# Performance work log

Measured on AMD Instinct MI355X. Metric: run time of the kernel, lower is better.

## Reference

```python
import math
import jax
import jax.numpy as jnp
from jax import lax
import numpy as np


D_MODEL = 1024
BATCH = 8
SEQ = 4096
DEPTH = 2

CHUNK = 64
N_BRANCH = 4
BRANCH_W = 512
SGU_BLOCK = 128
SGU_GROUPS = 4
SGU_GW = BRANCH_W // SGU_GROUPS
LRU_W = BRANCH_W
LRU_HEADS = 8
LRU_HD = LRU_W // LRU_HEADS
LRU_CONV = 4
LRU_C = 8.0
GDN_HEADS = 4
GDN_DK = 128
GDN_DV = 128
GDN_CONV = 4
POOL_WINDOWS = (2, 4, 8, 16)
POOL_GROUPS = 4
POOL_GW = BRANCH_W // POOL_GROUPS
D_FF = 2816
EPS = 1e-6
IN_SIZES = (BRANCH_W, BRANCH_W, LRU_W, LRU_W, GDN_HEADS * GDN_DK, GDN_HEADS * GDN_DK,
            GDN_HEADS * GDN_DV, GDN_HEADS * GDN_DV, GDN_HEADS, GDN_HEADS, BRANCH_W,
            N_BRANCH * D_MODEL)
P_IN = sum(IN_SIZES)


F32 = jnp.float32


def rms_norm(x, g):
    xf = x.astype(F32)
    y = xf * lax.rsqrt(jnp.mean(xf * xf, axis=-1, keepdims=True) + EPS)
    return (y * g.astype(F32)).astype(x.dtype)


def swiglu(h, wg, wu, wd):
    a = jnp.einsum('bsd,df->bsf', h, wg)
    b = jnp.einsum('bsd,df->bsf', h, wu)
    return jnp.einsum('bsf,fd->bsd', jax.nn.silu(a) * b, wd)


def causal_dwconv(x, w):
    K = w.shape[0]
    S = x.shape[1]
    xp = jnp.pad(x, ((0, 0), (K - 1, 0), (0, 0)))
    y = xp[:, 0:S] * w[0]
    for k in range(1, K):
        y = y + xp[:, k:k + S] * w[k]
    return y


def l2norm(t):
    return t * lax.rsqrt(jnp.sum(t * t, axis=-1, keepdims=True) + EPS)


def sgu_mixer(u, v, ln_g, ln_b, w_s, b_s):
    B, S, _ = u.shape
    u = jax.nn.gelu(u)
    vf = jax.nn.gelu(v).astype(F32)
    mu = jnp.mean(vf, axis=-1, keepdims=True)
    var = jnp.mean(jnp.square(vf - mu), axis=-1, keepdims=True)
    vn = (vf - mu) * lax.rsqrt(var + EPS) * ln_g.astype(F32) + ln_b.astype(F32)
    n = S // SGU_BLOCK
    vb = vn.reshape(B, n, SGU_BLOCK, SGU_GROUPS, SGU_GW)
    pos_chunk = jnp.arange(SGU_BLOCK) // CHUNK
    mask = pos_chunk[:, None] >= pos_chunk[None, :]
    w = jnp.where(mask[None], w_s.astype(F32), 0.0)
    mixed = jnp.einsum('gij,bnjgc->bnigc', w, vb) + b_s.astype(F32).T[None, None, :, :, None]
    return u * mixed.reshape(B, S, BRANCH_W).astype(u.dtype)


def rglru_mixer(xb, gate, conv_w, conv_b, wa, ba, wx, bx, lam):
    B, S, _ = xb.shape
    xc = (causal_dwconv(xb, conv_w) + conv_b).astype(F32)
    xh = xc.reshape(B, S, LRU_HEADS, LRU_HD)
    r = jax.nn.sigmoid(jnp.einsum('bshi,hij->bshj', xh, wa.astype(F32)).reshape(B, S, LRU_W) + ba.astype(F32))
    i = jax.nn.sigmoid(jnp.einsum('bshi,hij->bshj', xh, wx.astype(F32)).reshape(B, S, LRU_W) + bx.astype(F32))
    log_a = -LRU_C * r * jax.nn.softplus(-lam.astype(F32))
    a = jnp.exp(log_a)
    mult = jnp.sqrt(-jnp.expm1(2.0 * log_a))
    b = mult * (i * xc)

    def combine(left, right):
        a1, b1 = left
        a2, b2 = right
        return a1 * a2, a2 * b1 + b2

    _, h = lax.associative_scan(combine, (a, b), axis=1)
    return (h * jax.nn.gelu(gate.astype(F32))).astype(xb.dtype)


def gated_deltanet_mixer(q, k, v, z, beta_pre, alpha_pre, conv_w, a_log, dt_bias, norm_g):
    B, S, _ = q.shape
    H, C = GDN_HEADS, CHUNK
    n = S // C
    qkv = jax.nn.silu(causal_dwconv(jnp.concatenate([q, k, v], axis=-1), conv_w)).astype(F32)
    q, k, v = jnp.split(qkv, [H * GDN_DK, 2 * H * GDN_DK], axis=-1)
    q = l2norm(q.reshape(B, S, H, GDN_DK)) * (GDN_DK ** -0.5)
    k = l2norm(k.reshape(B, S, H, GDN_DK))
    v = v.reshape(B, S, H, GDN_DV)
    beta = jax.nn.sigmoid(beta_pre.astype(F32))
    g = -jnp.exp(a_log.astype(F32)) * jax.nn.softplus(alpha_pre.astype(F32) + dt_bias.astype(F32))

    def chunks(t):
        t = t.reshape((B, n, C, H) + t.shape[3:])
        return jnp.moveaxis(t, 3, 1)

    qc, kc, vc = chunks(q), chunks(k), chunks(v)
    bc, gc = chunks(beta), chunks(g)
    gcum = jnp.cumsum(gc, axis=-1)
    idx = jnp.arange(C)
    incl = idx[:, None] >= idx[None, :]
    strict = idx[:, None] > idx[None, :]
    decay = jnp.exp(jnp.where(incl, gcum[..., :, None] - gcum[..., None, :], -jnp.inf))
    kb = kc * bc[..., None]
    a_mat = jnp.where(strict, jnp.einsum('bhnid,bhnjd->bhnij', kb, kc) * decay, 0.0)
    eye = jnp.eye(C, dtype=F32)
    t_mat = lax.linalg.triangular_solve(eye + a_mat, jnp.broadcast_to(eye, a_mat.shape),
                                        left_side=True, lower=True, unit_diagonal=True)
    u = jnp.einsum('bhnij,bhnjd->bhnid', t_mat, vc * bc[..., None])
    w = jnp.einsum('bhnij,bhnjd->bhnid', t_mat, kb * jnp.exp(gcum)[..., None])
    attn = jnp.where(incl, jnp.einsum('bhnid,bhnjd->bhnij', qc, kc) * decay, 0.0)

    def step(state, inp):
        q_i, k_i, u_i, w_i, g_i, attn_i = inp
        v_new = u_i - jnp.einsum('bhcd,bhde->bhce', w_i, state)
        o = (jnp.einsum('bhcd,bhde->bhce', q_i * jnp.exp(g_i)[..., None], state)
             + jnp.einsum('bhij,bhje->bhie', attn_i, v_new))
        g_last = g_i[..., -1]
        state = (state * jnp.exp(g_last)[..., None, None]
                 + jnp.einsum('bhcd,bhce->bhde', k_i * jnp.exp(g_last[..., None] - g_i)[..., None], v_new))
        return state, o

    xs = tuple(jnp.moveaxis(t, 2, 0) for t in (qc, kc, u, w, gcum, attn))
    state0 = jnp.zeros((B, H, GDN_DK, GDN_DV), F32)
    _, o = lax.scan(step, state0, xs)
    o = jnp.transpose(o, (1, 0, 3, 2, 4)).reshape(B, S, H, GDN_DV)
    o = o * lax.rsqrt(jnp.mean(o * o, axis=-1, keepdims=True) + EPS) * norm_g.astype(F32)
    o = o * jax.nn.silu(z.astype(F32).reshape(B, S, H, GDN_DV))
    return o.reshape(B, S, H * GDN_DV).astype(z.dtype)


def pool_mixer(xd, w_pool, scale):
    B, S, _ = xd.shape
    xf = xd.astype(F32).reshape(B, S, POOL_GROUPS, POOL_GW)
    cs = jnp.cumsum(xf, axis=1)
    t = jnp.arange(S)
    outs = []
    for gi, win in enumerate(POOL_WINDOWS):
        c = cs[:, :, gi]
        prev = jnp.pad(c, ((0, 0), (win, 0), (0, 0)))[:, :S]
        cnt = jnp.minimum(t + 1, win).astype(F32)[None, :, None]
        outs.append((c - prev) / cnt - xf[:, :, gi])
    pooled = jnp.stack(outs, axis=2)
    y = jnp.einsum('bsgc,gcd->bsgd', pooled, w_pool.astype(F32)).reshape(B, S, BRANCH_W)
    return (y * scale.astype(F32)).astype(xd.dtype)


def setup_inputs(seed: int = 0) -> dict:
    key = jax.random.key(seed)
    ks = iter(jax.random.split(key, 40))
    L, D = DEPTH, D_MODEL

    def nrm(shape, scale):
        return jax.random.normal(next(ks), shape, F32) * scale

    def gain(shape):
        return 1.0 + 0.02 * jax.random.normal(next(ks), shape, F32)

    x = jax.random.normal(next(ks), (BATCH, SEQ, D), F32)
    ff1_norm = gain((L, D))
    ff1_wg = nrm((L, D, D_FF), D ** -0.5)
    ff1_wu = nrm((L, D, D_FF), D ** -0.5)
    ff1_wd = nrm((L, D_FF, D), D_FF ** -0.5)
    mix_norm = gain((L, D))
    w_in = nrm((L, D, P_IN), D ** -0.5)
    sgu_ln_g = gain((L, BRANCH_W))
    sgu_ln_b = nrm((L, BRANCH_W), 0.02)
    sgu_w = nrm((L, SGU_GROUPS, SGU_BLOCK, SGU_BLOCK), 0.5 * SGU_BLOCK ** -0.5)
    sgu_b = 1.0 + nrm((L, SGU_GROUPS, SGU_BLOCK), 0.1)
    lru_conv_w = nrm((L, LRU_CONV, LRU_W), LRU_CONV ** -0.5)
    lru_conv_b = nrm((L, LRU_W), 0.02)
    lru_wa = nrm((L, LRU_HEADS, LRU_HD, LRU_HD), LRU_HD ** -0.5)
    lru_ba = nrm((L, LRU_W), 0.02)
    lru_wx = nrm((L, LRU_HEADS, LRU_HD, LRU_HD), LRU_HD ** -0.5)
    lru_bx = nrm((L, LRU_W), 0.02)
    a_c = jax.random.uniform(next(ks), (L, LRU_W), F32, minval=0.9, maxval=0.999)
    a_base = a_c ** (1.0 / LRU_C)
    lru_lambda = jnp.log(a_base) - jnp.log1p(-a_base)
    gdn_conv_w = nrm((L, GDN_CONV, GDN_HEADS * (2 * GDN_DK + GDN_DV)), GDN_CONV ** -0.5)
    gdn_a_log = jnp.log(jax.random.uniform(next(ks), (L, GDN_HEADS), F32, minval=1.0, maxval=16.0))
    lo, hi = math.log(1e-3), math.log(1e-1)
    dt = jnp.exp(jax.random.uniform(next(ks), (L, GDN_HEADS), F32) * (hi - lo) + lo)
    gdn_dt_bias = dt + jnp.log(-jnp.expm1(-dt))
    gdn_norm_g = gain((L, GDN_DV))
    pool_w = nrm((L, POOL_GROUPS, POOL_GW, POOL_GW), POOL_GW ** -0.5)
    pool_scale = 1.0 + nrm((L, BRANCH_W), 0.1)
    w_branch = nrm((L, N_BRANCH, BRANCH_W, D), BRANCH_W ** -0.5)
    w_out = nrm((L, D, D), D ** -0.5)
    ff2_norm = gain((L, D))
    ff2_wg = nrm((L, D, D_FF), D ** -0.5)
    ff2_wu = nrm((L, D, D_FF), D ** -0.5)
    ff2_wd = nrm((L, D_FF, D), D_FF ** -0.5)
    final_norm = gain((D,))
    return {'x': x, 'ff1_norm': ff1_norm, 'ff1_wg': ff1_wg, 'ff1_wu': ff1_wu, 'ff1_wd': ff1_wd,
            'mix_norm': mix_norm, 'w_in': w_in, 'sgu_ln_g': sgu_ln_g, 'sgu_ln_b': sgu_ln_b,
            'sgu_w': sgu_w, 'sgu_b': sgu_b, 'lru_conv_w': lru_conv_w, 'lru_conv_b': lru_conv_b,
            'lru_wa': lru_wa, 'lru_ba': lru_ba, 'lru_wx': lru_wx, 'lru_bx': lru_bx,
            'lru_lambda': lru_lambda, 'gdn_conv_w': gdn_conv_w, 'gdn_a_log': gdn_a_log,
            'gdn_dt_bias': gdn_dt_bias, 'gdn_norm_g': gdn_norm_g, 'pool_w': pool_w,
            'pool_scale': pool_scale, 'w_branch': w_branch, 'w_out': w_out,
            'ff2_norm': ff2_norm, 'ff2_wg': ff2_wg, 'ff2_wu': ff2_wu, 'ff2_wd': ff2_wd,
            'final_norm': final_norm}


def reference(x, ff1_norm, ff1_wg, ff1_wu, ff1_wd, mix_norm, w_in, sgu_ln_g, sgu_ln_b,
              sgu_w, sgu_b, lru_conv_w, lru_conv_b, lru_wa, lru_ba, lru_wx, lru_bx,
              lru_lambda, gdn_conv_w, gdn_a_log, gdn_dt_bias, gdn_norm_g, pool_w,
              pool_scale, w_branch, w_out, ff2_norm, ff2_wg, ff2_wu, ff2_wd, final_norm):
    B, S, _ = x.shape
    split_at = np.cumsum(IN_SIZES)[:-1].tolist()
    for l in range(DEPTH):
        x = x + 0.5 * swiglu(rms_norm(x, ff1_norm[l]), ff1_wg[l], ff1_wu[l], ff1_wd[l])
        h = rms_norm(x, mix_norm[l])
        proj = jnp.einsum('bsd,dp->bsp', h, w_in[l])
        (a_u, a_v, b_x, b_g, c_q, c_k, c_v, c_z, c_beta, c_alpha, d_x,
         gate_pre) = jnp.split(proj, split_at, axis=-1)
        y_a = sgu_mixer(a_u, a_v, sgu_ln_g[l], sgu_ln_b[l], sgu_w[l], sgu_b[l])
        y_b = rglru_mixer(b_x, b_g, lru_conv_w[l], lru_conv_b[l], lru_wa[l], lru_ba[l],
                          lru_wx[l], lru_bx[l], lru_lambda[l])
        y_c = gated_deltanet_mixer(c_q, c_k, c_v, c_z, c_beta, c_alpha, gdn_conv_w[l],
                                   gdn_a_log[l], gdn_dt_bias[l], gdn_norm_g[l])
        y_d = pool_mixer(d_x, pool_w[l], pool_scale[l])
        ys = jnp.stack([y_a, y_b, y_c, y_d], axis=2)
        br = jnp.einsum('bsgc,gcd->bsgd', ys, w_branch[l])
        gates = jax.nn.sigmoid(gate_pre.astype(F32)).astype(x.dtype).reshape(B, S, N_BRANCH, D_MODEL)
        merged = jnp.sum(gates * br, axis=2)
# ... rest of the reference not shown
```

## Files before the change

### kernel.hip

```cpp
#include <hip/hip_runtime.h>
#include <hip/hip_cooperative_groups.h>
#include <cstdio>
namespace cg = cooperative_groups;

#ifndef MULTI_LAUNCH
#define MULTI_LAUNCH 0
#endif

#ifndef PH_MASK
#define PH_MASK 0xFFFFF
#endif
#define PHON(k) if constexpr ((PH_MASK >> (k)) & 1)
#define LAS __attribute__((address_space(3)))
typedef unsigned short bf16_t;
typedef short bf16x8 __attribute__((ext_vector_type(8)));
typedef short bf16x4 __attribute__((ext_vector_type(4)));
typedef float f32x4 __attribute__((ext_vector_type(4)));
typedef unsigned u32x4 __attribute__((ext_vector_type(4)));
typedef unsigned u32x2 __attribute__((ext_vector_type(2)));

constexpr int T = 32768, D = 1024, DFF = 2816, NSLAB = 2, TS = T / NSLAB, SEQ = 4096, PW = 8960, PIN = 8712;
constexpr int PC_AU = 0, PC_AV = 512, PC_BX = 1024, PC_BG = 1536, PC_CQ = 2048, PC_CK = 2560, PC_CV = 3072, PC_CZ = 3584, PC_DX = 4096, PC_GATE = 4608, PC_AB = 8704;
constexpr float EPS = 1e-6f;
constexpr int NTHR = 512;
// ... 690 lines not shown
#pragma unroll
        for (int e = 0; e < 16; ++e) { qkv[0][e] *= qn; qkv[1][e] *= kn; }
#pragma unroll
        for (int e = 0; e < 16; e += 2) { *(LAS unsigned*)(Ql + t * 136 + d0 + e) = cvt_pk_bf16(qkv[0][e], qkv[0][e + 1]); *(LAS unsigned*)(Kl + t * 136 + d0 + e) = cvt_pk_bf16(qkv[1][e], qkv[1][e + 1]); }
    }
    if (wid == 0) {
        const float al = AB[(size_t)(t0 + lane) * 8 + 4 + hh], be = AB[(size_t)(t0 + lane) * 8 + hh];
        float gv = -__expf(p.in[zz() + 19][l * 4 + hh]) * softplusf_(al + p.in[zz() + 20][l * 4 + hh]);
#pragma unroll
        for (int o = 1; o < 64; o <<= 1) { const float u = __shfl_up(gv, o); if (lane >= o) gv += u; }
        gc[lane] = gv; bt[lane] = sigmoidf_(be);
        if (lane == 63) edec[item] = __expf(gv);
    }
    __syncthreads();
    {
        const float bet = bt[t], gct = gc[t], eg = __expf(gct), ekd = __expf(gc[63] - gct);
#pragma unroll
        for (int e = 0; e < 16; ++e) { RHS[t * 260 + d0 + e] = qkv[2][e] * bet; RHS[t * 260 + 128 + d0 + e] = qkv[1][e] * bet * eg; }
        bf16_t* qdst = GQ + (size_t)(t0 + t) * 512 + hh * 128 + d0;
        u32x4 w0, w1;
        w0.x = cvt_pk_bf16(qkv[0][0] * eg, qkv[0][1] * eg); w0.y = cvt_pk_bf16(qkv[0][2] * eg, qkv[0][3] * eg); w0.z = cvt_pk_bf16(qkv[0][4] * eg, qkv[0][5] * eg); w0.w = cvt_pk_bf16(qkv[0][6] * eg, qkv[0][7] * eg);
        w1.x = cvt_pk_bf16(qkv[0][8] * eg, qkv[0][9] * eg); w1.y = cvt_pk_bf16(qkv[0][10] * eg, qkv[0][11] * eg); w1.z = cvt_pk_bf16(qkv[0][12] * eg, qkv[0][13] * eg); w1.w = cvt_pk_bf16(qkv[0][14] * eg, qkv[0][15] * eg);
        *(u32x4*)qdst = w0; *(u32x4*)(qdst + 8) = w1;
#pragma unroll
        for (int e = 0; e < 16; ++e) qkv[1][e] *= ekd;
    }
    {
        const int it = wid & 3, which = wid >> 2;
        LAS bf16_t* Xi = which ? Ql : Kl;
        bf16x8 af[4];
#pragma unroll
        for (int ks = 0; ks < 4; ++ks) af[ks] = *(const LAS bf16x8*)(Xi + (it * 16 + fr) * 136 + ks * 32 + fq * 8);
        const int i = it * 16 + fr; const float gci = gc[i], bti = bt[i];
#pragma unroll
        for (int jt = 0; jt < 4; ++jt) {
            f32x4 acc = (f32x4){0.f, 0.f, 0.f, 0.f};
#pragma unroll
            for (int ks = 0; ks < 4; ++ks) { const bf16x8 bf = *(const LAS bf16x8*)(Kl + (jt * 16 + fr) * 136 + ks * 32 + fq * 8); acc = __builtin_amdgcn_mfma_f32_16x16x32_bf16(bf, af[ks], acc, 0, 0, 0); }
            float v[4];
#pragma unroll
            for (int jj = 0; jj < 4; ++jj) { const int j = jt * 16 + fq * 4 + jj; const float dec = (i >= j) ? __expf(gci - gc[j]) : 0.f;
                v[jj] = which ? acc[jj] * dec : ((i > j) ? bti * acc[jj] * dec : 0.f); }
            if (which) { u32x2 o; o.x = cvt_pk_bf16(v[0], v[1]); o.y = cvt_pk_bf16(v[2], v[3]); *(u32x2*)(GA + (size_t)(t0 + i) * 256 + hh * 64 + jt * 16 + fq * 4) = o; }
            else *(LAS f32x4*)(Am + i * 64 + jt * 16 + fq * 4) = (f32x4){v[0], v[1], v[2], v[3]};
        }
    }
    __syncthreads();
    {
        LAS bf16_t* KDT = Ql;
#pragma unroll
        for (int e = 0; e < 16; ++e) KDT[(d0 + e) * 68 + t] = f2bf(qkv[1][e]);
    }
    if (tid < 256) {
        float x[64];
        int lz; asm volatile("v_mov_b32 %0, 0" : "=v"(lz));
        const LAS float* Amz = Am + lz;
#pragma unroll
        for (int i = 0; i < 64; ++i) x[i] = 0.f;
#pragma unroll
        for (int i = 0; i < 64; ++i) {
            float s = RHS[i * 260 + tid];
#pragma unroll
            for (int j4 = 0; j4 < (i + 3) / 4; ++j4) { const f32x4 a4 = *(const LAS f32x4*)(Amz + i * 64 + j4 * 4);
                s -= a4[0] * x[j4 * 4]; s -= a4[1] * x[j4 * 4 + 1]; s -= a4[2] * x[j4 * 4 + 2]; s -= a4[3] * x[j4 * 4 + 3]; }
            x[i] = s; RHS[i * 260 + tid] = s;
        }
    }
    __syncthreads();
    {
        const int seg = tid & 7;
        const LAS float* xr = RHS + t * 260 + seg * 32;
        bf16_t* dst = ((seg < 4) ? GU : GW) + (size_t)(t0 + t) * 512 + hh * 128 + (seg & 3) * 32;
#pragma unroll
        for (int q = 0; q < 4; ++q) { const f32x4 a = *(const LAS f32x4*)(xr + q * 8), b = *(const LAS f32x4*)(xr + q * 8 + 4);
            u32x4 w; w.x = cvt_pk_bf16(a[0], a[1]); w.y = cvt_pk_bf16(a[2], a[3]); w.z = cvt_pk_bf16(b[0], b[1]); w.w = cvt_pk_bf16(b[2], b[3]); *(u32x4*)(dst + q * 8) = w; }
        const LAS bf16_t* kr = Ql + (2 * t + (seg >> 2)) * 68 + (seg & 3) * 16;
        const u32x2 k0 = *(const LAS u32x2*)kr, k1 = *(const LAS u32x2*)(kr + 4), k2 = *(const LAS u32x2*)(kr + 8), k3 = *(const LAS u32x2*)(kr + 12);
        bf16_t* kdst = GK + (size_t)(t0 + t) * 512 + hh * 128 + seg * 16;
        *(u32x4*)kdst = (u32x4){k0.x, k0.y, k1.x, k1.y}; *(u32x4*)(kdst + 8) = (u32x4){k2.x, k2.y, k3.x, k3.y};
    }
    __syncthreads();
}

__device__ __forceinline__ void gdn_scan(LAS unsigned char* lds, const unsigned char* ws, float* oraw, const float* edec, int chain) {
    const int tid = ltid(), wid = __builtin_amdgcn_readfirstlane(tid >> 6), lane = tid & 63, fr = lane & 15, fq = lane >> 4;
    const int bl = chain >> 5, hh = (chain >> 3) & 3, es = chain & 7, e0 = es * 16;
    constexpr int BUF = 64512, O_W = 0, O_Q = 17408, O_KT = 34816, O_AT = 53248, O_U = 62464, O_PS = 2 * BUF, O_PV = 2 * BUF + 4096;
    const unsigned rb = (unsigned)(bl * 64) * 64u;
    const bool stager = (wid >= 2);
    int soff[10], doff[10];
    {
        const int sid = tid - 128;
#pragma unroll
        for (int s = 0; s < 10; ++s) {
            int idx = sid + 384 * s; if (idx >= 3712) idx -= 128;
            if (!stager) { soff[s] = 0; doff[s] = 0; }
            else if (idx < 1024) { const int row = idx >> 4, pc = idx & 15; soff[s] = (int)(WS_GDW + ((size_t)(rb + row) * 512 + hh * 128 + pc * 8) * 2); doff[s] = O_W + (row * 136 + pc * 8) * 2; }
            else if (idx < 2048) { const int i2 = idx - 1024, row = i2 >> 4, pc = i2 & 15; soff[s] = (int)(WS_GDQ + ((size_t)(rb + row) * 512 + hh * 128 + pc * 8) * 2); doff[s] = O_Q + (row * 136 + pc * 8) * 2; }
            else if (idx < 3072) { const int i2 = idx - 2048, row = i2 >> 4, pc = i2 & 15; soff[s] = (int)(WS_GDK + ((size_t)(rb + row) * 512 + hh * 128 + pc * 8) * 2); doff[s] = O_KT + ((2 * row + (pc >> 3)) * 72 + (pc & 7) * 8) * 2; }
            else if (idx < 3584) { const int i2 = idx - 3072, row = i2 >> 3, pc = i2 & 7; soff[s] = (int)(WS_GDA + ((size_t)(rb + row) * 256 + hh * 64 + pc * 8) * 2); doff[s] = O_AT + (row * 72 + pc * 8) * 2; }
            else { const int i2 = idx - 3584, row = i2 >> 1, pc = i2 & 1; soff[s] = (int)(WS_GDU + ((size_t)(rb + row) * 512 + hh * 128 + e0 + pc * 8) * 2); doff[s] = O_U + (row * 16 + pc * 8) * 2; }
        }
    }
    const unsigned step9 = (tid - 128 < 128) ? 32768u : 65536u;
#define SSTEP(s) ((s) < 8 ? 65536u : ((s) == 8 ? 32768u : step9))
    u32x4 stg[10];
    if (stager) {
#pragma unroll
        for (int s = 0; s < 10; ++s) stg[s] = *(const u32x4*)(ws + (unsigned)soff[s]);
#pragma unroll
        for (int s = 0; s < 10; ++s) *(LAS u32x4*)(lds + doff[s]) = stg[s];
#pragma unroll
        for (int s = 0; s < 10; ++s) stg[s] = *(const u32x4*)(ws + (unsigned)soff[s] + SSTEP(s));
    }
    if (wid == 1) {
#pragma unroll
        for (int kt = 0; kt < 4; ++kt) *(LAS u32x4*)(lds + O_PS + kt * 1024 + lane * 16) = (u32x4){0u, 0u, 0u, 0u};
    }
    const float dv = edec[bl * 256 + lane * 4 + hh];
    f32x4 Sacc[8];
#pragma unroll
    for (int d = 0; d < 8; ++d) Sacc[d] = (f32x4){0.f, 0.f, 0.f, 0.f};
    __syncthreads();
    for (int n = 0; n < 64; ++n) {
        const LAS unsigned char* B = lds + (n & 1) * BUF;
        const int t0 = (bl * 64 + n) * 64;
        f32x4 OS[4];
        bf16x8 vb[2];
        if (wid == 0) {
            f32x4 WS[4];
            bf16x8 sb[4];
#pragma unroll
            for (int kt = 0; kt < 4; ++kt) { u32x4 w; w.x = cvt_pk_bf16(Sacc[2 * kt][0], Sacc[2 * kt][1]); w.y = cvt_pk_bf16(Sacc[2 * kt][2], Sacc[2 * kt][3]);
                w.z = cvt_pk_bf16(Sacc[2 * kt + 1][0], Sacc[2 * kt + 1][1]); w.w = cvt_pk_bf16(Sacc[2 * kt + 1][2], Sacc[2 * kt + 1][3]); sb[kt] = __builtin_bit_cast(bf16x8, w); }
#pragma unroll
            for (int m = 0; m < 4; ++m) WS[m] = (f32x4){0.f, 0.f, 0.f, 0.f};
#pragma unroll
            for (int kt = 0; kt < 4; ++kt)
#pragma unroll
                for (int m = 0; m < 4; ++m) { const LAS unsigned char* wp = B + O_W + ((m * 16 + fr) * 136 + kt * 32 + fq * 4) * 2;
                    u32x4 wa; { const u32x2 lo = *(const LAS u32x2*)wp, hi = *(const LAS u32x2*)(wp + 32); wa.x = lo.x; wa.y = lo.y; wa.z = hi.x; wa.w = hi.y; }
                    WS[m] = __builtin_amdgcn_mfma_f32_16x16x32_bf16(__builtin_bit_cast(bf16x8, wa), sb[kt], WS[m], 0, 0, 0); }
#pragma unroll
            for (int m = 0; m < 4; ++m)
#pragma unroll
                for (int jj = 0; jj < 4; ++jj) WS[m][jj] = bf2f(*(const LAS bf16_t*)(B + O_U + ((m * 16 + fq * 4 + jj) * 16 + fr) * 2)) - WS[m][jj];
#pragma unroll
            for (int kc = 0; kc < 2; ++kc) { u32x4 w; w.x = cvt_pk_bf16(WS[2 * kc][0], WS[2 * kc][1]); w.y = cvt_pk_bf16(WS[2 * kc][2], WS[2 * kc][3]);
                w.z = cvt_pk_bf16(WS[2 * kc + 1][0], WS[2 * kc + 1][1]); w.w = cvt_pk_bf16(WS[2 * kc + 1][2], WS[2 * kc + 1][3]); vb[kc] = __builtin_bit_cast(bf16x8, w);
                *(LAS u32x4*)(lds + O_PV + kc * 1024 + lane * 16) = w; }
        } else if (wid == 1) {
#pragma unroll
            for (int m = 0; m < 4; ++m) OS[m] = (f32x4){0.f, 0.f, 0.f, 0.f};
#pragma unroll
            for (int kt = 0; kt < 4; ++kt) {
                const bf16x8 sbr = *(const LAS bf16x8*)(lds + O_PS + kt * 1024 + lane * 16);
#pragma unroll
                for (int m = 0; m < 4; ++m) { const LAS unsigned char* qp = B + O_Q + ((m * 16 + fr) * 136 + kt * 32 + fq * 4) * 2;
                    u32x4 qa; { const u32x2 lo = *(const LAS u32x2*)qp, hi = *(const LAS u32x2*)(qp + 32); qa.x = lo.x; qa.y = lo.y; qa.z = hi.x; qa.w = hi.y; }
                    OS[m] = __builtin_amdgcn_mfma_f32_16x16x32_bf16(__builtin_bit_cast(bf16x8, qa), sbr, OS[m], 0, 0, 0); }
            }
        }
        __syncthreads();
        if (wid == 0) {
            const float dec = __shfl(dv, n);
#pragma unroll
            for (int d = 0; d < 8; ++d) Sacc[d] *= dec;
#pragma unroll
            for (int kc = 0; kc < 2; ++kc)
#pragma unroll
                for (int d = 0; d < 8; ++d) { const LAS unsigned char* kp = B + O_KT + ((d * 16 + fr) * 72 + kc * 32 + fq * 4) * 2;
                    u32x4 a; { const u32x2 lo = *(const LAS u32x2*)kp, hi = *(const LAS u32x2*)(kp + 32); a.x = lo.x; a.y = lo.y; a.z = hi.x; a.w = hi.y; }
                    Sacc[d] = __builtin_amdgcn_mfma_f32_16x16x32_bf16(__builtin_bit_cast(bf16x8, a), vb[kc], Sacc[d], 0, 0, 0); }
#pragma unroll
            for (int kt = 0; kt < 4; ++kt) { u32x4 w; w.x = cvt_pk_bf16(Sacc[2 * kt][0], Sacc[2 * kt][1]); w.y = cvt_pk_bf16(Sacc[2 * kt][2], Sacc[2 * kt][3]);
                w.z = cvt_pk_bf16(Sacc[2 * kt + 1][0], Sacc[2 * kt + 1][1]); w.w = cvt_pk_bf16(Sacc[2 * kt + 1][2], Sacc[2 * kt + 1][3]);
                *(LAS u32x4*)(lds + O_PS + kt * 1024 + lane * 16) = w; }
        } else if (wid == 1) {
#pragma unroll
            for (int kc = 0; kc < 2; ++kc) {
                const bf16x8 vbr = *(const LAS bf16x8*)(lds + O_PV + kc * 1024 + lane * 16);
#pragma unroll
                for (int m = 0; m < 4; ++m) { const LAS unsigned char* ap = B + O_AT + ((m * 16 + fr) * 72 + kc * 32 + fq * 4) * 2;
                    u32x4 a; { const u32x2 lo = *(const LAS u32x2*)ap, hi = *(const LAS u32x2*)(ap + 32); a.x = lo.x; a.y = lo.y; a.z = hi.x; a.w = hi.y; }
                    OS[m] = __builtin_amdgcn_mfma_f32_16x16x32_bf16(__builtin_bit_cast(bf16x8, a), vbr, OS[m], 0, 0, 0); }
            }
            float* op = oraw + (size_t)(t0 + fq * 4) * 512 + hh * 128 + e0 + fr;
#pragma unroll
            for (int m = 0; m < 4; ++m)
#pragma unroll
                for (int jj = 0; jj < 4; ++jj) op[(size_t)(m * 16 + jj) * 512] = OS[m][jj];
        } else if (stager) {
            if (n + 1 < 64) { LAS unsigned char* Bn = lds + ((n + 1) & 1) * BUF;
#pragma unroll
                for (int s = 0; s < 10; ++s) *(LAS u32x4*)(Bn + doff[s]) = stg[s]; }
            if (n + 2 < 64) {
#pragma unroll
                for (int s = 0; s < 10; ++s) stg[s] = *(const u32x4*)(ws + (unsigned)soff[s] + (unsigned)(n + 2) * SSTEP(s)); }
        }
        __syncthreads();
    }
}
__device__ __forceinline__ void gdn_out(const Params& p, int l, const float* oraw, const bf16_t* proj, bf16_t* yc) {
    const int tid = ltid(), sub = tid & 15;
    const float* ng = p.in[zz() + 21] + l * 128 + sub * 8;
    const f32x4 g0 = *(const f32x4*)ng, g1 = *(const f32x4*)(ng + 4);
    for (int rowi = lbid() * 32 + (tid >> 4); rowi < TS * 4; rowi += lgdim() * 32) {
        const int t = rowi >> 2, hh = rowi & 3;
        const float* op = oraw + (size_t)t * 512 + hh * 128 + sub * 8;
        const f32x4 o0 = *(const f32x4*)op, o1 = *(const f32x4*)(op + 4);
        float ss = (o0[0] * o0[0] + o0[1] * o0[1]) + (o0[2] * o0[2] + o0[3] * o0[3]) + (o1[0] * o1[0] + o1[1] * o1[1]) + (o1[2] * o1[2] + o1[3] * o1[3]);
        ss += __shfl_xor(ss, 1); ss += __shfl_xor(ss, 2); ss += __shfl_xor(ss, 4); ss += __shfl_xor(ss, 8);
        const float rs = rsqrtf(ss * (1.0f / 128.0f) + EPS);
        const u32x4 z = *(const u32x4*)(proj + (size_t)t * PW + PC_CZ + hh * 128 + sub * 8);
        u32x4 w;
        w.x = cvt_pk_bf16(o0[0] * rs * g0[0] * siluf_(lo_bf(z.x)), o0[1] * rs * g0[1] * siluf_(hi_bf(z.x)));
        w.y = cvt_pk_bf16(o0[2] * rs * g0[2] * siluf_(lo_bf(z.y)), o0[3] * rs * g0[3] * siluf_(hi_bf(z.y)));
        w.z = cvt_pk_bf16(o1[0] * rs * g1[0] * siluf_(lo_bf(z.z)), o1[1] * rs * g1[1] * siluf_(hi_bf(z.z)));
        w.w = cvt_pk_bf16(o1[2] * rs * g1[2] * siluf_(lo_bf(z.w)), o1[3] * rs * g1[3] * siluf_(hi_bf(z.w)));
        *(u32x4*)(yc + (size_t)t * 512 + hh * 128 + sub * 8) = w;
    }
}

constexpr int PH_PER_LAYER = 22, N_PHASES = 2 * PH_PER_LAYER + 1;

__device__ __forceinline__ void run_phase(LAS unsigned char* lds, const Params& p, int ph) {
    unsigned char* ws = lptr(p.ws);
    bf16_t* hbuf = (bf16_t*)(ws + WS_H);
    bf16_t* act = (bf16_t*)(ws + WS_PROJ);
    bf16_t* proj = (bf16_t*)(ws + WS_PROJ);
    bf16_t* hslab = hbuf;
    bf16_t* merged = hbuf + (size_t)TS * D;
    float* oraw = (float*)(ws + WS_H);
    bf16_t* ys = (bf16_t*)(ws + WS_YS);
    float* AB = (float*)(ws + WS_AB);
    bf16_t* halo = (bf16_t*)(ws + WS_HALO);
    float* Aend = (float*)(ws + WS_AEND); float* Hend = (float*)(ws + WS_HEND); float* carry = (float*)(ws + WS_CARRY); float* edec = (float*)(ws + WS_EDEC);
    const bf16_t* waxt = (const bf16_t*)(ws + WS_WAXT); const bf16_t* pwt = (const bf16_t*)(ws + WS_PWT);
    const int G = lgdim(), c = lbid();
    if (ph == N_PHASES - 1) { PHON(0) rms_rows_f32_inplace(lptr(p.out), p.in[zz() + 30], T); return; }
    const int l = ph / PH_PER_LAYER, r = ph % PH_PER_LAYER;
    const float* xcur = (l == 0) ? p.in[zz() + 0] : lptr(p.out);
    if (r == 0) { PHON(1) convert_layer(lds, p, l); PHON(0) rms_rows_bf16(xcur, p.in[zz() + 1] + l * D, hbuf, T); return; }
    if (r == 1 || r == 20) { PHON(2) ph_gemm_swiglu(lds, hbuf, (const bf16_t*)(ws + (r == 1 ? WS_WGU1 : WS_WGU2)), act); return; }
    if (r == 2 || r == 21) { PHON(3) ph_gemm_resid(lds, act, (const bf16_t*)(ws + (r == 2 ? WS_WD1 : WS_WD2)), T, DFF, (r == 2) ? xcur : lptr(p.out), lptr(p.out), 0.5f); return; }
    if (r == 19) { rms_rows_bf16(lptr(p.out), p.in[zz() + 26] + l * D, hbuf, T); return; }
    const int slab = (r - 3) >> 3, q = (r - 3) & 7;
    float* xs = lptr(p.out) + (size_t)slab * TS * D;
    switch (q) {
    case 0: rms_rows_bf16(xs, p.in[zz() + 5] + l * D, hslab, TS); break;
    case 1: PHON(4) ph_gemm_proj(lds, hslab, (const bf16_t*)(ws + WS_WIN), proj, AB); break;
    case 2:
        PHON(7) for (int t = c; t < TS / 64; t += G) lru_tile(lds, p, l, proj, nullptr, waxt, Aend, Hend, carry, t, 0);
        if (G >= 256) { PHON(5) for (int t = c; t < (TS / 128) * 2; t += G) sgu_tile(lds, p, l, proj, ys, t); }
        break;
    case 3:
        PHON(8) for (int it = c; it < (TS / 64) * 4; it += G) gdn_prep(lds, p, l, proj, AB, (bf16_t*)(ws + WS_GDQ), (bf16_t*)(ws + WS_GDK), (bf16_t*)(ws + WS_GDU), (bf16_t*)(ws + WS_GDW), (bf16_t*)(ws + WS_GDA), edec, it);
        lru_carry(Aend, Hend, carry);
        break;
    case 4:
        PHON(9) if (c < 128 || G < 256) { for (int ch = c; ch < 128; ch += G) gdn_scan(lds, ws, oraw, edec, ch); }
        if (G >= 256) {
            if (c >= 128) {
                const int cc = c - 128, GG = G - 128;
                PHON(10) for (int t = cc; t < TS / 128; t += GG) lru_tile(lds, p, l, proj, ys + (size_t)TS * 512, waxt, Aend, Hend, carry, t, 1);
                PHON(5) for (int t = (TS / 128) * 2 + cc; t < (TS / 128) * 4; t += GG) sgu_tile(lds, p, l, proj, ys, t);
                PHON(6) for (int t = cc; t < TS / 64; t += GG) pool_tile(lds, p, l, proj, ys + (size_t)3 * TS * 512, halo, pwt, t);
            }
        } else {
            for (int t = c; t < TS / 64; t += G) lru_tile(lds, p, l, proj, ys + (size_t)TS * 512, waxt, Aend, Hend, carry, t, 1);
            for (int t = c; t < (TS / 128) * 4; t += G) sgu_tile(lds, p, l, proj, ys, t);
            for (int t = c; t < TS / 64; t += G) pool_tile(lds, p, l, proj, ys + (size_t)3 * TS * 512, halo, pwt, t);
        }
        break;
    case 5: if (G >= 256) { for (int t = TS / 128 + c; t < TS / 64; t += G) lru_tile(lds, p, l, proj, ys + (size_t)TS * 512, waxt, Aend, Hend, carry, t, 1); }
        PHON(11) gdn_out(p, l, oraw, proj, ys + (size_t)2 * TS * 512); break;
    case 6: PHON(12) ph_gemm_branch(lds, ys, (const bf16_t*)(ws + WS_WB), proj, merged); break;
    default: PHON(13) ph_gemm_resid(lds, merged, (const bf16_t*)(ws + WS_WOUT), TS, D, xs, xs, 1.0f); break;
    }
}

extern __shared__ __attribute__((aligned(16))) unsigned char smem_dyn[];

#ifndef DUP_TYPE
#define DUP_TYPE -1
#endif
__device__ __forceinline__ int phase_type(int ph) {
    if (ph == N_PHASES - 1) return 12;
    const int r = ph % PH_PER_LAYER;
    if (r == 0) return 0; if (r == 1 || r == 20) return 1; if (r == 2 || r == 21) return 2; if (r == 19) return 11;
    const int q = (r - 3) & 7;
    return 3 + q;
}
__global__ void __launch_bounds__(NTHR) fwd_megakernel(Params p) {
    cg::grid_group grid = cg::this_grid();
    LAS unsigned char* lds = (LAS unsigned char*)smem_dyn;
    volatile LAS unsigned* st = (volatile LAS unsigned*)(lds + LDS_BYTES - 16);
    if (threadIdx.x == 0) { st[0] = 0u; st[1] = 0u; }
    __syncthreads();
    const XcdBarrier xb = xcd_barrier_post((unsigned*)(p.ws + WS_BAR), st);
    grid.sync();
    for (int ph = p.ph_lo; ph < p.ph_hi; ++ph) {
        if (ph > p.ph_lo) xcd_barrier(xb);
        run_phase(lds, p, ph);
#if DUP_TYPE == 6
        if (phase_type(ph) == 6) { xcd_barrier(xb); run_phase(lds, p, ph - 2); xcd_barrier(xb); run_phase(lds, p, ph - 1); xcd_barrier(xb); run_phase(lds, p, ph); }
#elif DUP_TYPE >= 0
        if (phase_type(ph) == DUP_TYPE) { xcd_barrier(xb); run_phase(lds, p, ph); }
#endif
    }
}

extern "C" void kernel_launch(void* const* d_in, const int* in_sizes, int n_in, void* d_out, int out_size, void* d_ws, size_t ws_size, hipStream_t stream) {
    static int grid_blocks = 0;
    if (grid_blocks == 0) {
        if (n_in != 31 || out_size != T * D || ws_size < WS_END) { fprintf(stderr, "kernel_launch: unexpected shapes (n_in %d out %d ws %zu need %zu)\n", n_in, out_size, ws_size, (size_t)WS_END); grid_blocks = -1; return; }
        int dev = 0, cus = 0, per_cu = 0;
        hipGetDevice(&dev);
        hipDeviceGetAttribute(&cus, hipDeviceAttributeMultiprocessorCount, dev);
        if (hipFuncSetAttribute((const void*)fwd_megakernel, hipFuncAttributeMaxDynamicSharedMemorySize, LDS_BYTES) != hipSuccess) { fprintf(stderr, "kernel_launch: hipFuncSetAttribute failed\n"); grid_blocks = -1; return; }
        hipOccupancyMaxActiveBlocksPerMultiprocessor(&per_cu, (const void*)fwd_megakernel, NTHR, LDS_BYTES);
        if (per_cu < 1) { fprintf(stderr, "kernel_launch: occupancy query returned %d\n", per_cu); per_cu = 1; }
        grid_blocks = cus * per_cu;
    }
    if (grid_blocks < 0) return;
    Params p{};
    for (int i = 0; i < 31; ++i) p.in[i] = (const float*)d_in[i];
    p.out = (float*)d_out; p.ws = (unsigned char*)d_ws;
    hipMemsetAsync((unsigned char*)d_ws + WS_BAR, 0, 16384, stream);
    p.ph_lo = 0; p.ph_hi = N_PHASES;
    void* args[] = {&p};
    hipError_t e = hipLaunchCooperativeKernel((const void*)fwd_megakernel, dim3(grid_blocks), dim3(NTHR), args, LDS_BYTES, stream);
    if (e != hipSuccess) fprintf(stderr, "cooperative launch failed: %s (grid %d)\n", hipGetErrorString(e), grid_blocks);
}
```

Measured before the change: 6.389 ms.

## Use async global-to-LDS DMA and batched LDS reads in GDN scan, rebalance pool tiles

The gated DeltaNet scan's staging warps now use global_load_lds to copy the next chunk directly into the double-buffered LDS, replacing the register staging round trip. The compute warps issue all of their ds_read_b64 fragment loads up front with immediate offsets and a single wait before the MFMA chain, so LDS latency is exposed once per step rather than per tile. Half of the pool tiles are moved onto the blocks running the scan chains so the other blocks carry less load in that phase. The risks are the hand-written waitcnt and barrier placement around the async copies, and a longer critical path for the scan blocks.

```diff
diff --git a/kernel.hip b/kernel.hip
--- a/kernel.hip
+++ b/kernel.hip
@@ -796,37 +796,35 @@
     __syncthreads();
 }
 
+template <int OFF> __device__ __forceinline__ void dsr64(u32x2& d, unsigned addr) { asm volatile("ds_read_b64 %0, %1 offset:%2" : "=v"(d) : "v"(addr), "n"(OFF)); }
+__device__ __forceinline__ void lgkm_wait8(u32x2& a, u32x2& b, u32x2& c, u32x2& d, u32x2& e, u32x2& f, u32x2& g, u32x2& h) {
+    asm volatile("s_waitcnt lgkmcnt(0)" : "+v"(a), "+v"(b), "+v"(c), "+v"(d), "+v"(e), "+v"(f), "+v"(g), "+v"(h)); }
+template <int RS  , int NK, int NM> struct FragSet { u32x2 lo[NK][NM], hi[NK][NM]; };
 __device__ __forceinline__ void gdn_scan(LAS unsigned char* lds, const unsigned char* ws, float* oraw, const float* edec, int chain) {
     const int tid = ltid(), wid = __builtin_amdgcn_readfirstlane(tid >> 6), lane = tid & 63, fr = lane & 15, fq = lane >> 4;
     const int bl = chain >> 5, hh = (chain >> 3) & 3, es = chain & 7, e0 = es * 16;
     constexpr int BUF = 64512, O_W = 0, O_Q = 17408, O_KT = 34816, O_AT = 53248, O_U = 62464, O_PS = 2 * BUF, O_PV = 2 * BUF + 4096;
     const unsigned rb = (unsigned)(bl * 64) * 64u;
     const bool stager = (wid >= 2);
-    int soff[10], doff[10];
-    {
-        const int sid = tid - 128;
-#pragma unroll
-        for (int s = 0; s < 10; ++s) {
-            int idx = sid + 384 * s; if (idx >= 3712) idx -= 128;
-            if (!stager) { soff[s] = 0; doff[s] = 0; }
-            else if (idx < 1024) { const int row = idx >> 4, pc = idx & 15; soff[s] = (int)(WS_GDW + ((size_t)(rb + row) * 512 + hh * 128 + pc * 8) * 2); doff[s] = O_W + (row * 136 + pc * 8) * 2; }
-            else if (idx < 2048) { const int i2 = idx - 1024, row = i2 >> 4, pc = i2 & 15; soff[s] = (int)(WS_GDQ + ((size_t)(rb + row) * 512 + hh * 128 + pc * 8) * 2); doff[s] = O_Q + (row * 136 + pc * 8) * 2; }
-            else if (idx < 3072) { const int i2 = idx - 2048, row = i2 >> 4, pc = i2 & 15; soff[s] = (int)(WS_GDK + ((size_t)(rb + row) * 512 + hh * 128 + pc * 8) * 2); doff[s] = O_KT + ((2 * row + (pc >> 3)) * 72 + (pc & 7) * 8) * 2; }
-            else if (idx < 3584) { const int i2 = idx - 3072, row = i2 >> 3, pc = i2 & 7; soff[s] = (int)(WS_GDA + ((size_t)(rb + row) * 256 + hh * 64 + pc * 8) * 2); doff[s] = O_AT + (row * 72 + pc * 8) * 2; }
-            else { const int i2 = idx - 3584, row = i2 >> 1, pc = i2 & 1; soff[s] = (int)(WS_GDU + ((size_t)(rb + row) * 512 + hh * 128 + e0 + pc * 8) * 2); doff[s] = O_U + (row * 16 + pc * 8) * 2; }
-        }
-    }
-    const unsigned step9 = (tid - 128 < 128) ? 32768u : 65536u;
-#define SSTEP(s) ((s) < 8 ? 65536u : ((s) == 8 ? 32768u : step9))
-    u32x4 stg[10];
-    if (stager) {
-#pragma unroll
-        for (int s = 0; s < 10; ++s) stg[s] = *(const u32x4*)(ws + (unsigned)soff[s]);
-#pragma unroll
-        for (int s = 0; s < 10; ++s) *(LAS u32x4*)(lds + doff[s]) = stg[s];
-#pragma unroll
-        for (int s = 0; s < 10; ++s) stg[s] = *(const u32x4*)(ws + (unsigned)soff[s] + SSTEP(s));
-    }
+    unsigned soff[11];
+#pragma unroll
+    for (int i = 0; i < 11; ++i) {
+        const int blk = (wid - 2) + 6 * i;
+        const int q = blk * 64 + lane;
+        unsigned o = 0u;
+        if (stager && blk < 63) {
+            if (q < 1088) { const int row = q / 17, pc = min(q % 17, 15); o = (unsigned)(WS_GDW + ((size_t)(rb + row) * 512 + hh * 128 + pc * 8) * 2); }
+            else if (q < 2176) { const int q2 = q - 1088, row = q2 / 17, pc = min(q2 % 17, 15); o = (unsigned)(WS_GDQ + ((size_t)(rb + row) * 512 + hh * 128 + pc * 8) * 2); }
+            else if (q < 3328) { const int q2 = q - 2176, d = q2 / 9, pc = min(q2 % 9, 7); o = (unsigned)(WS_GDK + ((size_t)(rb + (d >> 1)) * 512 + hh * 128 + (d & 1) * 64 + pc * 8) * 2); }
+            else if (q < 3904) { const int q2 = q - 3328, row = q2 / 9, pc = min(q2 % 9, 7); o = (unsigned)(WS_GDA + ((size_t)(rb + row) * 256 + hh * 64 + pc * 8) * 2); }
+            else { const int q2 = q - 3904, row = q2 >> 1, pc = q2 & 1; o = (unsigned)(WS_GDU + ((size_t)(rb + row) * 512 + hh * 128 + e0 + pc * 8) * 2); }
+        }
+        soff[i] = o;
+    }
+#define SCAN_DMA(chunk, bufsel) do { _Pragma("unroll") for (int i = 0; i < 11; ++i) { const int blk = (wid - 2) + 6 * i; if (blk < 63) { \
+        const unsigned stp = (blk >= 52 && blk < 61) ? 32768u : 65536u; \
+        __builtin_amdgcn_global_load_lds((const unsigned*)(ws + soff[i] + (unsigned)(chunk) * stp), (LAS unsigned*)(lds + (bufsel) * BUF + blk * 1024), 16, 0, 0); } } } while (0)
+    if (stager) { SCAN_DMA(0, 0); asm volatile("s_waitcnt vmcnt(0)" ::: "memory"); }
     if (wid == 1) {
 #pragma unroll
         for (int kt = 0; kt < 4; ++kt) *(LAS u32x4*)(lds + O_PS + kt * 1024 + lane * 16) = (u32x4){0u, 0u, 0u, 0u};
@@ -841,7 +839,8 @@
         const int t0 = (bl * 64 + n) * 64;
         f32x4 OS[4];
         bf16x8 vb[2];
-        if (wid == 0) {
+        if (stager) { if (n + 1 < 64) SCAN_DMA(n + 1, (n + 1) & 1); }
+        else if (wid == 0) {
             f32x4 WS[4];
             bf16x8 sb[4];
 #pragma unroll
@@ -849,12 +848,34 @@
                 w.z = cvt_pk_bf16(Sacc[2 * kt + 1][0], Sacc[2 * kt + 1][1]); w.w = cvt_pk_bf16(Sacc[2 * kt + 1][2], Sacc[2 * kt + 1][3]); sb[kt] = __builtin_bit_cast(bf16x8, w); }
 #pragma unroll
             for (int m = 0; m < 4; ++m) WS[m] = (f32x4){0.f, 0.f, 0.f, 0.f};
-#pragma unroll
-            for (int kt = 0; kt < 4; ++kt)
-#pragma unroll
-                for (int m = 0; m < 4; ++m) { const LAS unsigned char* wp = B + O_W + ((m * 16 + fr) * 136 + kt * 32 + fq * 4) * 2;
-                    u32x4 wa; { const u32x2 lo = *(const LAS u32x2*)wp, hi = *(const LAS u32x2*)(wp + 32); wa.x = lo.x; wa.y = lo.y; wa.z = hi.x; wa.w = hi.y; }
-                    WS[m] = __builtin_amdgcn_mfma_f32_16x16x32_bf16(__builtin_bit_cast(bf16x8, wa), sb[kt], WS[m], 0, 0, 0); }
+            {
+                u32x2 wlo[4][4], whi[4][4];
+                const unsigned bw = (unsigned)(unsigned long)(B + O_W + (fr * 136 + fq * 4) * 2);
+                dsr64<0>(wlo[0][0], bw); dsr64<32>(whi[0][0], bw);
+                dsr64<4352>(wlo[0][1], bw); dsr64<4384>(whi[0][1], bw);
+                dsr64<8704>(wlo[0][2], bw); dsr64<8736>(whi[0][2], bw);
+                dsr64<13056>(wlo[0][3], bw); dsr64<13088>(whi[0][3], bw);
+                dsr64<64>(wlo[1][0], bw); dsr64<96>(whi[1][0], bw);
+                dsr64<4416>(wlo[1][1], bw); dsr64<4448>(whi[1][1], bw);
+                dsr64<8768>(wlo[1][2], bw); dsr64<8800>(whi[1][2], bw);
+                dsr64<13120>(wlo[1][3], bw); dsr64<13152>(whi[1][3], bw);
+                dsr64<128>(wlo[2][0], bw); dsr64<160>(whi[2][0], bw);
+                dsr64<4480>(wlo[2][1], bw); dsr64<4512>(whi[2][1], bw);
+                dsr64<8832>(wlo[2][2], bw); dsr64<8864>(whi[2][2], bw);
+                dsr64<13184>(wlo[2][3], bw); dsr64<13216>(whi[2][3], bw);
+                dsr64<192>(wlo[3][0], bw); dsr64<224>(whi[3][0], bw);
+                dsr64<4544>(wlo[3][1], bw); dsr64<4576>(whi[3][1], bw);
+                dsr64<8896>(wlo[3][2], bw); dsr64<8928>(whi[3][2], bw);
+                dsr64<13248>(wlo[3][3], bw); dsr64<13280>(whi[3][3], bw);
+                lgkm_wait8(wlo[0][0], wlo[0][1], wlo[0][2], wlo[0][3], wlo[1][0], wlo[1][1], wlo[1][2], wlo[1][3]);
+                lgkm_wait8(wlo[2][0], wlo[2][1], wlo[2][2], wlo[2][3], wlo[3][0], wlo[3][1], wlo[3][2], wlo[3][3]);
+                lgkm_wait8(whi[0][0], whi[0][1], whi[0][2], whi[0][3], whi[1][0], whi[1][1], whi[1][2], whi[1][3]);
+                lgkm_wait8(whi[2][0], whi[2][1], whi[2][2], whi[2][3], whi[3][0], whi[3][1], whi[3][2], whi[3][3]);
+#pragma unroll
+                for (int kt = 0; kt < 4; ++kt)
+#pragma unroll
+                    for (int m = 0; m < 4; ++m) WS[m] = __builtin_amdgcn_mfma_f32_16x16x32_bf16(__builtin_bit_cast(bf16x8, (u32x4){wlo[kt][m].x, wlo[kt][m].y, whi[kt][m].x, whi[kt][m].y}), sb[kt], WS[m], 0, 0, 0);
+            }
 #pragma unroll
             for (int m = 0; m < 4; ++m)
 #pragma unroll
@@ -866,38 +887,94 @@
         } else if (wid == 1) {
 #pragma unroll
             for (int m = 0; m < 4; ++m) OS[m] = (f32x4){0.f, 0.f, 0.f, 0.f};
-#pragma unroll
-            for (int kt = 0; kt < 4; ++kt) {
-                const bf16x8 sbr = *(const LAS bf16x8*)(lds + O_PS + kt * 1024 + lane * 16);
-#pragma unroll
-                for (int m = 0; m < 4; ++m) { const LAS unsigned char* qp = B + O_Q + ((m * 16 + fr) * 136 + kt * 32 + fq * 4) * 2;
-                    u32x4 qa; { const u32x2 lo = *(const LAS u32x2*)qp, hi = *(const LAS u32x2*)(qp + 32); qa.x = lo.x; qa.y = lo.y; qa.z = hi.x; qa.w = hi.y; }
-                    OS[m] = __builtin_amdgcn_mfma_f32_16x16x32_bf16(__builtin_bit_cast(bf16x8, qa), sbr, OS[m], 0, 0, 0); }
+            {
+                u32x2 qlo[4][4], qhi[4][4]; bf16x8 sbr[4];
+#pragma unroll
+                for (int kt = 0; kt < 4; ++kt) sbr[kt] = *(const LAS bf16x8*)(lds + O_PS + kt * 1024 + lane * 16);
+                const unsigned bq = (unsigned)(unsigned long)(B + O_Q + (fr * 136 + fq * 4) * 2);
+                dsr64<0>(qlo[0][0], bq); dsr64<32>(qhi[0][0], bq);
+                dsr64<4352>(qlo[0][1], bq); dsr64<4384>(qhi[0][1], bq);
+                dsr64<8704>(qlo[0][2], bq); dsr64<8736>(qhi[0][2], bq);
+                dsr64<13056>(qlo[0][3], bq); dsr64<13088>(qhi[0][3], bq);
+                dsr64<64>(qlo[1][0], bq); dsr64<96>(qhi[1][0], bq);
+                dsr64<4416>(qlo[1][1], bq); dsr64<4448>(qhi[1][1], bq);
+                dsr64<8768>(qlo[1][2], bq); dsr64<8800>(qhi[1][2], bq);
+                dsr64<13120>(qlo[1][3], bq); dsr64<13152>(qhi[1][3], bq);
+                dsr64<128>(qlo[2][0], bq); dsr64<160>(qhi[2][0], bq);
+                dsr64<4480>(qlo[2][1], bq); dsr64<4512>(qhi[2][1], bq);
+                dsr64<8832>(qlo[2][2], bq); dsr64<8864>(qhi[2][2], bq);
+                dsr64<13184>(qlo[2][3], bq); dsr64<13216>(qhi[2][3], bq);
+                dsr64<192>(qlo[3][0], bq); dsr64<224>(qhi[3][0], bq);
+                dsr64<4544>(qlo[3][1], bq); dsr64<4576>(qhi[3][1], bq);
+                dsr64<8896>(qlo[3][2], bq); dsr64<8928>(qhi[3][2], bq);
+                dsr64<13248>(qlo[3][3], bq); dsr64<13280>(qhi[3][3], bq);
+                lgkm_wait8(qlo[0][0], qlo[0][1], qlo[0][2], qlo[0][3], qlo[1][0], qlo[1][1], qlo[1][2], qlo[1][3]);
+                lgkm_wait8(qlo[2][0], qlo[2][1], qlo[2][2], qlo[2][3], qlo[3][0], qlo[3][1], qlo[3][2], qlo[3][3]);
+                lgkm_wait8(qhi[0][0], qhi[0][1], qhi[0][2], qhi[0][3], qhi[1][0], qhi[1][1], qhi[1][2], qhi[1][3]);
+                lgkm_wait8(qhi[2][0], qhi[2][1], qhi[2][2], qhi[2][3], qhi[3][0], qhi[3][1], qhi[3][2], qhi[3][3]);
+#pragma unroll
+                for (int kt = 0; kt < 4; ++kt)
+#pragma unroll
+                    for (int m = 0; m < 4; ++m) OS[m] = __builtin_amdgcn_mfma_f32_16x16x32_bf16(__builtin_bit_cast(bf16x8, (u32x4){qlo[kt][m].x, qlo[kt][m].y, qhi[kt][m].x, qhi[kt][m].y}), sbr[kt], OS[m], 0, 0, 0);
             }
         }
-        __syncthreads();
+        asm volatile("s_waitcnt lgkmcnt(0)" ::: "memory"); __builtin_amdgcn_s_barrier(); asm volatile("" ::: "memory");
         if (wid == 0) {
             const float dec = __shfl(dv, n);
 #pragma unroll
             for (int d = 0; d < 8; ++d) Sacc[d] *= dec;
-#pragma unroll
-            for (int kc = 0; kc < 2; ++kc)
-#pragma unroll
-                for (int d = 0; d < 8; ++d) { const LAS unsigned char* kp = B + O_KT + ((d * 16 + fr) * 72 + kc * 32 + fq * 4) * 2;
-                    u32x4 a; { const u32x2 lo = *(const LAS u32x2*)kp, hi = *(const LAS u32x2*)(kp + 32); a.x = lo.x; a.y = lo.y; a.z = hi.x; a.w = hi.y; }
-                    Sacc[d] = __builtin_amdgcn_mfma_f32_16x16x32_bf16(__builtin_bit_cast(bf16x8, a), vb[kc], Sacc[d], 0, 0, 0); }
+            {
+                u32x2 klo[2][8], khi[2][8];
+                const unsigned bk = (unsigned)(unsigned long)(B + O_KT + (fr * 72 + fq * 4) * 2);
+                dsr64<0>(klo[0][0], bk); dsr64<32>(khi[0][0], bk);
+                dsr64<2304>(klo[0][1], bk); dsr64<2336>(khi[0][1], bk);
+                dsr64<4608>(klo[0][2], bk); dsr64<4640>(khi[0][2], bk);
+                dsr64<6912>(klo[0][3], bk); dsr64<6944>(khi[0][3], bk);
+                dsr64<9216>(klo[0][4], bk); dsr64<9248>(khi[0][4], bk);
+                dsr64<11520>(klo[0][5], bk); dsr64<11552>(khi[0][5], bk);
+                dsr64<13824>(klo[0][6], bk); dsr64<13856>(khi[0][6], bk);
+                dsr64<16128>(klo[0][7], bk); dsr64<16160>(khi[0][7], bk);
+                dsr64<64>(klo[1][0], bk); dsr64<96>(khi[1][0], bk);
+                dsr64<2368>(klo[1][1], bk); dsr64<2400>(khi[1][1], bk);
+                dsr64<4672>(klo[1][2], bk); dsr64<4704>(khi[1][2], bk);
+                dsr64<6976>(klo[1][3], bk); dsr64<7008>(khi[1][3], bk);
+                dsr64<9280>(klo[1][4], bk); dsr64<9312>(khi[1][4], bk);
+                dsr64<11584>(klo[1][5], bk); dsr64<11616>(khi[1][5], bk);
+                dsr64<13888>(klo[1][6], bk); dsr64<13920>(khi[1][6], bk);
+                dsr64<16192>(klo[1][7], bk); dsr64<16224>(khi[1][7], bk);
+                lgkm_wait8(klo[0][0], klo[0][1], klo[0][2], klo[0][3], klo[0][4], klo[0][5], klo[0][6], klo[0][7]);
+                lgkm_wait8(klo[1][0], klo[1][1], klo[1][2], klo[1][3], klo[1][4], klo[1][5], klo[1][6], klo[1][7]);
+                lgkm_wait8(khi[0][0], khi[0][1], khi[0][2], khi[0][3], khi[0][4], khi[0][5], khi[0][6], khi[0][7]);
+                lgkm_wait8(khi[1][0], khi[1][1], khi[1][2], khi[1][3], khi[1][4], khi[1][5], khi[1][6], khi[1][7]);
+#pragma unroll
+                for (int kc = 0; kc < 2; ++kc)
+#pragma unroll
+                    for (int d = 0; d < 8; ++d) Sacc[d] = __builtin_amdgcn_mfma_f32_16x16x32_bf16(__builtin_bit_cast(bf16x8, (u32x4){klo[kc][d].x, klo[kc][d].y, khi[kc][d].x, khi[kc][d].y}), vb[kc], Sacc[d], 0, 0, 0);
+            }
 #pragma unroll
             for (int kt = 0; kt < 4; ++kt) { u32x4 w; w.x = cvt_pk_bf16(Sacc[2 * kt][0], Sacc[2 * kt][1]); w.y = cvt_pk_bf16(Sacc[2 * kt][2], Sacc[2 * kt][3]);
                 w.z = cvt_pk_bf16(Sacc[2 * kt + 1][0], Sacc[2 * kt + 1][1]); w.w = cvt_pk_bf16(Sacc[2 * kt + 1][2], Sacc[2 * kt + 1][3]);
                 *(LAS u32x4*)(lds + O_PS + kt * 1024 + lane * 16) = w; }
         } else if (wid == 1) {
-#pragma unroll
-            for (int kc = 0; kc < 2; ++kc) {
-                const bf16x8 vbr = *(const LAS bf16x8*)(lds + O_PV + kc * 1024 + lane * 16);
-#pragma unroll
-                for (int m = 0; m < 4; ++m) { const LAS unsigned char* ap = B + O_AT + ((m * 16 + fr) * 72 + kc * 32 + fq * 4) * 2;
-                    u32x4 a; { const u32x2 lo = *(const LAS u32x2*)ap, hi = *(const LAS u32x2*)(ap + 32); a.x = lo.x; a.y = lo.y; a.z = hi.x; a.w = hi.y; }
-                    OS[m] = __builtin_amdgcn_mfma_f32_16x16x32_bf16(__builtin_bit_cast(bf16x8, a), vbr, OS[m], 0, 0, 0); }
+            {
+                u32x2 alo[2][4], ahi[2][4]; bf16x8 vbr[2];
+#pragma unroll
+                for (int kc = 0; kc < 2; ++kc) vbr[kc] = *(const LAS bf16x8*)(lds + O_PV + kc * 1024 + lane * 16);
+                const unsigned ba = (unsigned)(unsigned long)(B + O_AT + (fr * 72 + fq * 4) * 2);
+                dsr64<0>(alo[0][0], ba); dsr64<32>(ahi[0][0], ba);
+                dsr64<2304>(alo[0][1], ba); dsr64<2336>(ahi[0][1], ba);
+                dsr64<4608>(alo[0][2], ba); dsr64<4640>(ahi[0][2], ba);
+                dsr64<6912>(alo[0][3], ba); dsr64<6944>(ahi[0][3], ba);
+                dsr64<64>(alo[1][0], ba); dsr64<96>(ahi[1][0], ba);
+                dsr64<2368>(alo[1][1], ba); dsr64<2400>(ahi[1][1], ba);
+                dsr64<4672>(alo[1][2], ba); dsr64<4704>(ahi[1][2], ba);
+                dsr64<6976>(alo[1][3], ba); dsr64<7008>(ahi[1][3], ba);
+                lgkm_wait8(alo[0][0], alo[0][1], alo[0][2], alo[0][3], alo[1][0], alo[1][1], alo[1][2], alo[1][3]);
+                lgkm_wait8(ahi[0][0], ahi[0][1], ahi[0][2], ahi[0][3], ahi[1][0], ahi[1][1], ahi[1][2], ahi[1][3]);
+#pragma unroll
+                for (int kc = 0; kc < 2; ++kc)
+#pragma unroll
+                    for (int m = 0; m < 4; ++m) OS[m] = __builtin_amdgcn_mfma_f32_16x16x32_bf16(__builtin_bit_cast(bf16x8, (u32x4){alo[kc][m].x, alo[kc][m].y, ahi[kc][m].x, ahi[kc][m].y}), vbr[kc], OS[m], 0, 0, 0);
             }
             float* op = oraw + (size_t)(t0 + fq * 4) * 512 + hh * 128 + e0 + fr;
 #pragma unroll
@@ -905,15 +982,11 @@
 #pragma unroll
                 for (int jj = 0; jj < 4; ++jj) op[(size_t)(m * 16 + jj) * 512] = OS[m][jj];
         } else if (stager) {
-            if (n + 1 < 64) { LAS unsigned char* Bn = lds + ((n + 1) & 1) * BUF;
-#pragma unroll
-                for (int s = 0; s < 10; ++s) *(LAS u32x4*)(Bn + doff[s]) = stg[s]; }
-            if (n + 2 < 64) {
-#pragma unroll
-                for (int s = 0; s < 10; ++s) stg[s] = *(const u32x4*)(ws + (unsigned)soff[s] + (unsigned)(n + 2) * SSTEP(s)); }
+            asm volatile("s_waitcnt vmcnt(0)" ::: "memory");
         }
         __syncthreads();
     }
+#undef SCAN_DMA
 }
 __device__ __forceinline__ void gdn_out(const Params& p, int l, const float* oraw, const bf16_t* proj, bf16_t* yc) {
     const int tid = ltid(), sub = tid & 15;
@@ -974,12 +1047,13 @@
         break;
     case 4:
         PHON(9) if (c < 128 || G < 256) { for (int ch = c; ch < 128; ch += G) gdn_scan(lds, ws, oraw, edec, ch); }
+        if (G >= 256 && c < 128) { PHON(6) for (int t = c; t < TS / 128; t += 128) pool_tile(lds, p, l, proj, ys + (size_t)3 * TS * 512, halo, pwt, t); }
         if (G >= 256) {
             if (c >= 128) {
                 const int cc = c - 128, GG = G - 128;
                 PHON(10) for (int t = cc; t < TS / 128; t += GG) lru_tile(lds, p, l, proj, ys + (size_t)TS * 512, waxt, Aend, Hend, carry, t, 1);
                 PHON(5) for (int t = (TS / 128) * 2 + cc; t < (TS / 128) * 4; t += GG) sgu_tile(lds, p, l, proj, ys, t);
-                PHON(6) for (int t = cc; t < TS / 64; t += GG) pool_tile(lds, p, l, proj, ys + (size_t)3 * TS * 512, halo, pwt, t);
+                PHON(6) for (int t = TS / 128 + cc; t < TS / 64; t += GG) pool_tile(lds, p, l, proj, ys + (size_t)3 * TS * 512, halo, pwt, t);
             }
         } else {
             for (int t = c; t < TS / 64; t += G) lru_tile(lds, p, l, proj, ys + (size_t)TS * 512, waxt, Aend, Hend, carry, t, 1);
```

Result: no change. 6.268 ms (-1.9%).
